# Optimization experiments

Hardware: AMD Instinct MI355X
Metric: run time of the kernel (lower is better)

Reference implementation:

```python
import math
import jax
import jax.numpy as jnp
from jax import lax

D_MODEL = 1024
BATCH = 4
SEQ = 8192
DEPTH = 1

CHUNK = 64
Q_BLOCK = 128
ATTN_WIDTH = 1024
SSM_WIDTH = 1024
MIX_WIDTH = ATTN_WIDTH + SSM_WIDTH
HEAD_DIM = 64
V_HEAD_DIM = 2 * HEAD_DIM
ATTN_HEADS = ATTN_WIDTH // V_HEAD_DIM
SSM_GROUP = 16
SSM_GROUPS = SSM_WIDTH // SSM_GROUP
SSM_STATE = 64
ROPE_THETA = 10000.0
NORM_EPS = 1e-6
MASK_VALUE = -1e30
IN_SPLITS = (ATTN_WIDTH, 2 * ATTN_WIDTH, 3 * ATTN_WIDTH, 4 * ATTN_WIDTH, 4 * ATTN_WIDTH + SSM_WIDTH)
IN_COLS = 4 * ATTN_WIDTH + 2 * SSM_WIDTH


def rms_norm(x, g):
    xf = x.astype(jnp.float32)
    y = xf * lax.rsqrt(jnp.mean(xf * xf, axis=-1, keepdims=True) + NORM_EPS)
    return (y * g.astype(jnp.float32)).astype(x.dtype)


def rope(x, cos, sin):
    half = x.shape[-1] // 2
    x1, x2 = x[..., :half], x[..., half:]
    return jnp.concatenate([x1 * cos - x2 * sin, x2 * cos + x1 * sin], axis=-1)


def diff_attention(q, k, v, lam):
    b_, h_, _, s_, d = q.shape
    nblk = s_ // Q_BLOCK
    scale = d ** -0.5
    qb = q.reshape(b_, h_, 2, nblk, Q_BLOCK, d).transpose(3, 0, 1, 2, 4, 5)
    k_chunk = jnp.arange(s_) // CHUNK

    def one_block(args):
        i, qi = args
        s = jnp.einsum('bhmqd,bhmkd->bhmqk', qi, k).astype(jnp.float32) * scale
        q_chunk = (i * Q_BLOCK + jnp.arange(Q_BLOCK)) // CHUNK
        allowed = k_chunk[None, :] <= q_chunk[:, None]
        s = jnp.where(allowed, s, MASK_VALUE)
        p = jax.nn.softmax(s, axis=-1)
        w = p[:, :, 0] - lam * p[:, :, 1]
        return jnp.einsum('bhqk,bhkv->bhqv', w.astype(v.dtype), v)

    out = lax.map(one_block, (jnp.arange(nblk), qb))
    return out.transpose(1, 0, 3, 2, 4).reshape(b_, s_, h_, v.shape[-1])


def _complex_affine_combine(e1, e2):
    a1r, a1i, b1r, b1i = e1
    a2r, a2i, b2r, b2i = e2
    ar = a2r * a1r - a2i * a1i
    ai = a2r * a1i + a2i * a1r
    br = a2r * b1r - a2i * b1i + b2r
    bi = a2r * b1i + a2i * b1r + b2i
    return (ar, ai, br, bi)


def s5_ssm(u, a_re, a_im, log_dt, b_re, b_im, c_re, c_im, d_skip):
    b_, s_, w_ = u.shape
    n_chunks = s_ // CHUNK
    f32 = jnp.float32
    uf = u.astype(f32)
    uc = uf.reshape(b_, n_chunks, CHUNK, SSM_GROUPS, SSM_GROUP).transpose(1, 0, 2, 3, 4)
    dt = jnp.exp(log_dt.astype(f32))[:, None]
    ar, ai = a_re.astype(f32), a_im.astype(f32)
    mag = jnp.exp(ar * dt)
    abar_re, abar_im = mag * jnp.cos(ai * dt), mag * jnp.sin(ai * dt)
    nr, ni = abar_re - 1.0, abar_im
    den = ar * ar + ai * ai
    f_re = (nr * ar + ni * ai) / den
    f_im = (ni * ar - nr * ai) / den
    br_, bi_ = b_re.astype(f32), b_im.astype(f32)
    bb_re = f_re[..., None] * br_ - f_im[..., None] * bi_
    bb_im = f_re[..., None] * bi_ + f_im[..., None] * br_
    cr, ci = c_re.astype(f32), c_im.astype(f32)
    a_seq_re = jnp.broadcast_to(abar_re[None, None], (1, CHUNK, SSM_GROUPS, SSM_STATE))
    a_seq_im = jnp.broadcast_to(abar_im[None, None], (1, CHUNK, SSM_GROUPS, SSM_STATE))

    def chunk_step(carry, u_c):
        prev_re, prev_im = carry
        bu_re = jnp.einsum('bcgh,gph->bcgp', u_c, bb_re)
        bu_im = jnp.einsum('bcgh,gph->bcgp', u_c, bb_im)
        acum_re, acum_im, h_re, h_im = lax.associative_scan(
            _complex_affine_combine, (a_seq_re, a_seq_im, bu_re, bu_im), axis=1)
        h_re = h_re + acum_re * prev_re[:, None] - acum_im * prev_im[:, None]
        h_im = h_im + acum_re * prev_im[:, None] + acum_im * prev_re[:, None]
        y = jnp.einsum('bcgp,ghp->bcgh', h_re, cr) - jnp.einsum('bcgp,ghp->bcgh', h_im, ci)
        return (h_re[:, -1], h_im[:, -1]), y

    init = (jnp.zeros((b_, SSM_GROUPS, SSM_STATE), f32), jnp.zeros((b_, SSM_GROUPS, SSM_STATE), f32))
    _, ys = lax.scan(chunk_step, init, uc)
    y = ys.transpose(1, 0, 2, 3, 4).reshape(b_, s_, w_)
    y = y + d_skip.astype(f32) * uf
    return y.astype(u.dtype)


def setup_inputs(seed: int = 0) -> dict:
    key = jax.random.key(seed)
    ks = jax.random.split(key, 24)
    f32 = jnp.float32

    def nrm(k, shape, scale):
        return jax.random.normal(k, shape, f32) * scale

    n_idx = jnp.arange(SSM_STATE, dtype=f32)
    gps = (DEPTH, SSM_GROUPS, SSM_STATE)
    return {
        "x": nrm(ks[0], (BATCH, SEQ, D_MODEL), 1.0),
        "c": nrm(ks[1], (BATCH, D_MODEL), 1.0),
        "w_ada": nrm(ks[2], (DEPTH, D_MODEL, 3 * D_MODEL), 0.5 * D_MODEL ** -0.5),
        "b_ada": nrm(ks[3], (DEPTH, 3 * D_MODEL), 0.02),
        "norm_g": 1.0 + nrm(ks[4], (DEPTH, D_MODEL), 0.02),
        "w_in": nrm(ks[5], (DEPTH, D_MODEL, IN_COLS), D_MODEL ** -0.5),
        "q_norm_g": 1.0 + nrm(ks[6], (DEPTH, HEAD_DIM), 0.02),
        "k_norm_g": 1.0 + nrm(ks[7], (DEPTH, HEAD_DIM), 0.02),
        "lam_q1": nrm(ks[8], (DEPTH, HEAD_DIM), 0.1),
        "lam_k1": nrm(ks[9], (DEPTH, HEAD_DIM), 0.1),
        "lam_q2": nrm(ks[10], (DEPTH, HEAD_DIM), 0.1),
        "lam_k2": nrm(ks[11], (DEPTH, HEAD_DIM), 0.1),
        "head_norm_g": 1.0 + nrm(ks[12], (DEPTH, V_HEAD_DIM), 0.02),
        "ssm_a_re": -0.5 + nrm(ks[13], gps, 0.01),
        "ssm_a_im": math.pi * n_idx + nrm(ks[14], gps, 0.01),
        "ssm_log_dt": jax.random.uniform(ks[15], (DEPTH, SSM_GROUPS), f32, math.log(1e-3), math.log(1e-1)),
        "ssm_b_re": nrm(ks[16], (DEPTH, SSM_GROUPS, SSM_STATE, SSM_GROUP), (2 * SSM_GROUP) ** -0.5),
        "ssm_b_im": nrm(ks[17], (DEPTH, SSM_GROUPS, SSM_STATE, SSM_GROUP), (2 * SSM_GROUP) ** -0.5),
        "ssm_c_re": nrm(ks[18], (DEPTH, SSM_GROUPS, SSM_GROUP, SSM_STATE), SSM_STATE ** -0.5),
        "ssm_c_im": nrm(ks[19], (DEPTH, SSM_GROUPS, SSM_GROUP, SSM_STATE), SSM_STATE ** -0.5),
        "ssm_d": nrm(ks[20], (DEPTH, SSM_WIDTH), 1.0),
        "w_glu": nrm(ks[21], (DEPTH, SSM_WIDTH, SSM_WIDTH), SSM_WIDTH ** -0.5),
        "b_glu": nrm(ks[22], (DEPTH, SSM_WIDTH), 0.02),
        "w_out": nrm(ks[23], (DEPTH, MIX_WIDTH, D_MODEL), MIX_WIDTH ** -0.5),
    }


def reference(x, c, w_ada, b_ada, norm_g, w_in, q_norm_g, k_norm_g, lam_q1, lam_k1, lam_q2, lam_k2,
              head_norm_g, ssm_a_re, ssm_a_im, ssm_log_dt, ssm_b_re, ssm_b_im, ssm_c_re, ssm_c_im,
              ssm_d, w_glu, b_glu, w_out):
    b_, s_, _ = x.shape
    f32 = jnp.float32
    pos = jnp.arange(s_, dtype=f32)
    inv_freq = 1.0 / (ROPE_THETA ** (jnp.arange(0, HEAD_DIM, 2, dtype=f32) / HEAD_DIM))
    ang = pos[:, None] * inv_freq[None, :]
    cos, sin = jnp.cos(ang).astype(x.dtype), jnp.sin(ang).astype(x.dtype)

    for l in range(DEPTH):
        lam_init = 0.8 - 0.6 * math.exp(-0.3 * l)
        mod = jax.nn.silu(c) @ w_ada[l] + b_ada[l]
        shift, scale, gate = jnp.split(mod, 3, axis=-1)
        h = rms_norm(x, norm_g[l]) * (1.0 + scale[:, None, :]) + shift[:, None, :]
        proj = h @ w_in[l]
        q, k, v, g_attn, u, g_ssm = jnp.split(proj, IN_SPLITS, axis=-1)

        q = q.reshape(b_, s_, ATTN_HEADS, 2, HEAD_DIM).transpose(0, 2, 3, 1, 4)
        k = k.reshape(b_, s_, ATTN_HEADS, 2, HEAD_DIM).transpose(0, 2, 3, 1, 4)
        v = v.reshape(b_, s_, ATTN_HEADS, V_HEAD_DIM).transpose(0, 2, 1, 3)
        q = rope(rms_norm(q, q_norm_g[l]), cos, sin)
        k = rope(rms_norm(k, k_norm_g[l]), cos, sin)
        lam = (jnp.exp(jnp.sum(lam_q1[l].astype(f32) * lam_k1[l].astype(f32)))
               - jnp.exp(jnp.sum(lam_q2[l].astype(f32) * lam_k2[l].astype(f32))) + lam_init)
        o = diff_attention(q, k, v, lam)
        o = rms_norm(o, head_norm_g[l]) * (1.0 - lam_init)
        o = o.reshape(b_, s_, ATTN_WIDTH) * jax.nn.silu(g_attn)

        y = s5_ssm(u, ssm_a_re[l], ssm_a_im[l], ssm_log_dt[l], ssm_b_re[l], ssm_b_im[l],
                   ssm_c_re[l], ssm_c_im[l], ssm_d[l])
        z = jax.nn.gelu(y)
        z = z * jax.nn.sigmoid(z @ w_glu[l] + b_glu[l])
        z = z * jax.nn.silu(g_ssm)

        mixed = jnp.concatenate([o, z], axis=-1) @ w_out[l]
        x = x + gate[:, None, :] * mixed
    return x
```

## Files before the change

kernel.hip:

```cpp
#include <hip/hip_runtime.h>
#include <hip/hip_cooperative_groups.h>
#include <cstdio>
#include <cstdint>
namespace cg = cooperative_groups;
__device__ __forceinline__ int lane_id() { int t = (int)threadIdx.x; asm volatile("" : "+v"(t)); return t & 63; }
namespace pg8 {
#define PG8_LAS __attribute__((address_space(3)))
typedef unsigned short bf16_t;
typedef short bf16x8 __attribute__((ext_vector_type(8)));
typedef float f32x4 __attribute__((ext_vector_type(4)));
typedef unsigned u32x4 __attribute__((ext_vector_type(4)));
constexpr int BM = 256, BK = 64, HALF = 128, HTB = HALF * BK * 2  , STAGE_BYTES = 8 * HTB, NXCD = 8, WGM = 8;

__host__ __device__ __forceinline__ int lds_byte(int r, int c) { const int st = (r >> 4) * 2 + (c >> 5), rr = r & 15, cc = c & 31, ob = rr * 64 + cc * 2; return st * 1024 + (ob ^ (((ob >> 9) & 1) << 5)); }
__host__ __device__ __forceinline__ void stage_rc(int b, int& R, int& C) { const int st = b / 1024, sb = b % 1024, swz = sb ^ (((sb >> 9) & 1) << 5); R = (st >> 1) * 16 + swz / 64; C = (st & 1) * 32 + (swz % 64) / 2; }
__host__ __device__ __forceinline__ int perm32(int rho) { const int n = rho >> 4, i = rho & 15; return 8 * (i >> 2) + 4 * n + (i & 3); }

struct Unit { int pm, pn; };
struct Gemm { const bf16_t* A; const bf16_t* Bt; int M, N, K; };

struct StaticOrder {
    int nM, nN, nwg, G, c;
    __host__ __device__ void init(int M, int N, int G_, int c_) { nM = M / BM; nN = N / BM; nwg = nM * nN; G = G_; c = c_; }
    __host__ __device__ bool next(int i, Unit& u) const {
// ... 22 lines not shown
    __device__ __forceinline__ void operator()(const f32x4 (&acc)[2][2][4][2], const Unit& u, int wr, int wc, int fr, int fq) const {
        const int tt = u.pn >> 2, p4 = u.pn & 3;
        const int row0 = u.pm * BM + wr * 64 + fr;
        if (tt < 2) {
            const float* gw = (tt == 0) ? qg : kg; bf16_t* dst = (tt == 0) ? Q : K; const float sc = (tt == 0) ? QSCALE : 1.0f;
            f32x4 gv[2][2];
#pragma unroll
            for (int bj = 0; bj < 2; ++bj)
#pragma unroll
                for (int n = 0; n < 2; ++n) gv[bj][n] = *(const f32x4*)(gw + bj * 32 + 8 * fq + 4 * n) * sc;
            const int hm = p4 * 4 + wc;
#pragma unroll
            for (int ai = 0; ai < 2; ++ai)
#pragma unroll
                for (int m = 0; m < 4; ++m) {
                    const int row = row0 + ai * HALF + m * 16; const int s = row & 8191;
                    f32x4 v[2][2]; float ss = 0.f;
#pragma unroll
                    for (int bj = 0; bj < 2; ++bj)
#pragma unroll
                        for (int n = 0; n < 2; ++n) { v[bj][n] = acc[ai][bj][m][n]; const f32x4 q = v[bj][n] * v[bj][n]; ss += (q[0] + q[1]) + (q[2] + q[3]); }
                    ss += __shfl_xor(ss, 16); ss += __shfl_xor(ss, 32);
                    const float rs = __builtin_amdgcn_rsqf(ss * (1.0f / 64.0f) + 1e-6f);
                    u32x4 w0, w1;
                    {
                        const f32x4 c0 = *(const f32x4*)(rope_cos + s * 32 + 8 * fq), c1 = *(const f32x4*)(rope_cos + s * 32 + 8 * fq + 4);
                        const f32x4 s0 = *(const f32x4*)(rope_sin + s * 32 + 8 * fq), s1 = *(const f32x4*)(rope_sin + s * 32 + 8 * fq + 4);
                        const f32x4 a0 = v[0][0] * rs * gv[0][0], a1 = v[0][1] * rs * gv[0][1], b0 = v[1][0] * rs * gv[1][0], b1 = v[1][1] * rs * gv[1][1];
                        const f32x4 o10 = a0 * c0 - b0 * s0, o11 = a1 * c1 - b1 * s1, o20 = b0 * c0 + a0 * s0, o21 = b1 * c1 + a1 * s1;
                        w0.x = cvt_pk_bf16(o10[0], o10[1]); w0.y = cvt_pk_bf16(o10[2], o10[3]); w0.z = cvt_pk_bf16(o11[0], o11[1]); w0.w = cvt_pk_bf16(o11[2], o11[3]);
                        w1.x = cvt_pk_bf16(o20[0], o20[1]); w1.y = cvt_pk_bf16(o20[2], o20[3]); w1.z = cvt_pk_bf16(o21[0], o21[1]); w1.w = cvt_pk_bf16(o21[2], o21[3]);
                    }
                    bf16_t* rp = dst + (size_t)row * 1024 + hm * 64 + 8 * fq;
                    *(u32x4*)(rp) = w0; *(u32x4*)(rp + 32) = w1;
                }
        } else {
#pragma unroll
            for (int ai = 0; ai < 2; ++ai)
#pragma unroll
                for (int m = 0; m < 4; ++m) {
                    const int row = row0 + ai * HALF + m * 16;
#pragma unroll
                    for (int bj = 0; bj < 2; ++bj) {
                        f32x4 v0 = acc[ai][bj][m][0], v1 = acc[ai][bj][m][1];
                        const int col = p4 * 256 + bj * HALF + wc * 32 + 8 * fq;
                        if (tt == 3 || tt == 5) {
#pragma unroll
                            for (int e = 0; e < 4; ++e) { v0[e] = silu_f(v0[e]); v1[e] = silu_f(v1[e]); }
                        }
                        u32x4 w; w.x = cvt_pk_bf16(v0[0], v0[1]); w.y = cvt_pk_bf16(v0[2], v0[3]); w.z = cvt_pk_bf16(v1[0], v1[1]); w.w = cvt_pk_bf16(v1[2], v1[3]);
                        if (tt == 4) {
                            const int b = row >> 13, s = row & 8191, g = col >> 4;
                            *(u32x4*)(UC + ((size_t)(b * 64 + g) * 8192 + s) * 16 + (col & 15)) = w;
                        } else if (tt == 2) {
                            const int b = row >> 13, s = row & 8191, hh = col >> 7, d0 = col & 127;
                            const int sp = (s & ~15) | (s & 3) | (((s >> 3) & 1) << 2) | (((s >> 2) & 1) << 3);
                            bf16_t* vt = V + ((size_t)((b * 8 + hh) * 128 + d0)) * 8192 + sp;
                            vt[0 * 8192] = (bf16_t)(w.x & 0xffffu); vt[1 * 8192] = (bf16_t)(w.x >> 16); vt[2 * 8192] = (bf16_t)(w.y & 0xffffu); vt[3 * 8192] = (bf16_t)(w.y >> 16);
                            vt[4 * 8192] = (bf16_t)(w.z & 0xffffu); vt[5 * 8192] = (bf16_t)(w.z >> 16); vt[6 * 8192] = (bf16_t)(w.w & 0xffffu); vt[7 * 8192] = (bf16_t)(w.w >> 16);
                        } else {
                            bf16_t* base = (tt == 3) ? GA : GS;
                            *(u32x4*)(base + (size_t)row * 1024 + col) = w;
                        }
                    }
                }
        }
    }
};

struct EpiGlu {
    static constexpr bool PERM = true, AFTER_DRAIN = false;
    const bf16_t* GY; const bf16_t* GS; const float* bias; bf16_t* MIX;
    __device__ __forceinline__ void operator()(const f32x4 (&acc)[2][2][4][2], const Unit& u, int wr, int wc, int fr, int fq) const {
        const int row0 = u.pm * BM + wr * 64 + fr, col0 = u.pn * BM + wc * 32 + 8 * fq;
        f32x4 bv[2][2];
#pragma unroll
        for (int bj = 0; bj < 2; ++bj)
#pragma unroll
            for (int n = 0; n < 2; ++n) bv[bj][n] = *(const f32x4*)(bias + col0 + bj * HALF + 4 * n);
#pragma unroll
        for (int ai = 0; ai < 2; ++ai)
#pragma unroll
            for (int m = 0; m < 4; ++m) {
                const int row = row0 + ai * HALF + m * 16;
#pragma unroll
                for (int bj = 0; bj < 2; ++bj) {
                    const int col = col0 + bj * HALF;
                    const u32x4 gy = *(const u32x4*)(GY + (size_t)row * 1024 + col), gs = *(const u32x4*)(GS + (size_t)row * 1024 + col);
                    const f32x4 v0 = acc[ai][bj][m][0] + bv[bj][0], v1 = acc[ai][bj][m][1] + bv[bj][1];
                    u32x4 w;
                    w.x = cvt_pk_bf16(bf_lo(gy.x) * sigmoid_f(v0[0]) * bf_lo(gs.x), bf_hi(gy.x) * sigmoid_f(v0[1]) * bf_hi(gs.x));
                    w.y = cvt_pk_bf16(bf_lo(gy.y) * sigmoid_f(v0[2]) * bf_lo(gs.y), bf_hi(gy.y) * sigmoid_f(v0[3]) * bf_hi(gs.y));
                    w.z = cvt_pk_bf16(bf_lo(gy.z) * sigmoid_f(v1[0]) * bf_lo(gs.z), bf_hi(gy.z) * sigmoid_f(v1[1]) * bf_hi(gs.z));
                    w.w = cvt_pk_bf16(bf_lo(gy.w) * sigmoid_f(v1[2]) * bf_lo(gs.w), bf_hi(gy.w) * sigmoid_f(v1[3]) * bf_hi(gs.w));
                    *(u32x4*)(MIX + (size_t)row * 2048 + 1024 + col) = w;
                }
            }
    }
};

struct EpiOut {
    static constexpr bool PERM = true, AFTER_DRAIN = false;
    const float* x; const float* mod; float* out;
    __device__ __forceinline__ void operator()(const f32x4 (&acc)[2][2][4][2], const Unit& u, int wr, int wc, int fr, int fq) const {
        const int row0 = u.pm * BM + wr * 64 + fr, col0 = u.pn * BM + wc * 32 + 8 * fq;
        const int b = (u.pm * BM) >> 13;
        f32x4 gv[2][2];
#pragma unroll
        for (int bj = 0; bj < 2; ++bj)
#pragma unroll
            for (int n = 0; n < 2; ++n) gv[bj][n] = *(const f32x4*)(mod + b * 3072 + 2048 + col0 + bj * HALF + 4 * n);
#pragma unroll
        for (int ai = 0; ai < 2; ++ai)
#pragma unroll
            for (int mh = 0; mh < 2; ++mh) {
                f32x4 xv[2][2][2];
#pragma unroll
                for (int mm = 0; mm < 2; ++mm) { const size_t off = (size_t)(row0 + ai * HALF + (2 * mh + mm) * 16) * 1024 + col0;
#pragma unroll
                    for (int bj = 0; bj < 2; ++bj)
#pragma unroll
                        for (int n = 0; n < 2; ++n) xv[mm][bj][n] = *(const f32x4*)(x + off + bj * HALF + 4 * n); }
                asm volatile("" ::: "memory");
#pragma unroll
                for (int mm = 0; mm < 2; ++mm) { const size_t off = (size_t)(row0 + ai * HALF + (2 * mh + mm) * 16) * 1024 + col0;
#pragma unroll
                    for (int bj = 0; bj < 2; ++bj)
#pragma unroll
                        for (int n = 0; n < 2; ++n) *(f32x4*)(out + off + bj * HALF + 4 * n) = xv[mm][bj][n] + gv[bj][n] * acc[ai][bj][2 * mh + mm][n]; }
                asm volatile("" ::: "memory");
            }
    }
};
template <class Epi, class Sched, bool ALIGN_EPI = false, bool SP2 = false>
__device__ __forceinline__ void gemm_phase(PG8_LAS unsigned char* lds, const Gemm g, const Sched& S, const Epi& E, const int wid) {
    const int lane = lane_id(), tid = wid * 64 + lane, wr = wid >> 2, wc = wid & 3, fr = lane & 15, fq = lane >> 4;
    const int K = g.K, nt = K / BK;
    unsigned voffA[2], voffB[2];
#pragma unroll
    for (int i = 0; i < 2; ++i) { int R, C; stage_rc(tid * 16 + i * 8192, R, C); const int Rb = Epi::PERM ? ((R & ~31) + perm32(R & 31)) : R;
        voffA[i] = (unsigned)(R * K + C) * 2u; voffB[i] = (unsigned)(Rb * K + C) * 2u; }
    const size_t kstep = (size_t)(BK * 2);
    const size_t hstep = (size_t)HALF * K * 2;
    const size_t tstep = 2 * hstep;
    const unsigned ldsw = (unsigned)wid * 1024u;
    const int aoff = lds_byte(wr * 64 + fr, fq * 8), boff = lds_byte(wc * 32 + fr, fq * 8);
#define PG8_SA(b, h) (((b) * 2 + (h)) * HTB)
#define PG8_SB(b, h) ((4 + (b) * 2 + (h)) * HTB)
#define PG8_STAGE(bufoff, gbase, voff) do { _Pragma("unroll") for (int _i = 0; _i < 2; ++_i) \
        __builtin_amdgcn_global_load_lds((const unsigned*)((const char*)(gbase) + (voff)[_i]), (PG8_LAS unsigned*)(lds + (bufoff) + ldsw + _i * 8192), 16, 0, 0); } while (0)
#define PG8_LDA(dst, b, h) do { _Pragma("unroll") for (int m = 0; m < 4; ++m) _Pragma("unroll") for (int k = 0; k < 2; ++k) dst[m][k] = *(const PG8_LAS bf16x8*)(lds + PG8_SA(b, h) + aoff + m * 2048 + k * 1024); } while (0)
#define PG8_LDB(dst, b, h) do { _Pragma("unroll") for (int n = 0; n < 2; ++n) _Pragma("unroll") for (int k = 0; k < 2; ++k) dst[n][k] = *(const PG8_LAS bf16x8*)(lds + PG8_SB(b, h) + boff + n * 2048 + k * 1024); } while (0)
#define PG8_MMA(ai, bj, At, Bt) do { __builtin_amdgcn_s_setprio(1); _Pragma("unroll") for (int m = 0; m < 4; ++m) _Pragma("unroll") for (int n = 0; n < 2; ++n) _Pragma("unroll") for (int k = 0; k < 2; ++k) \
        acc[ai][bj][m][n] = __builtin_amdgcn_mfma_f32_16x16x32_bf16(Bt[n][k], At[m][k], acc[ai][bj][m][n], 0, 0, 0); __builtin_amdgcn_s_setprio(0); } while (0)
#define PG8_WAIT_V(n) asm volatile("s_waitcnt vmcnt(" #n ")" ::: "memory")
#define PG8_WAIT_L(n) asm volatile("s_waitcnt lgkmcnt(" #n ")" ::: "memory")
#define PG8_BAR __builtin_amdgcn_s_barrier()
#define PG8_SCHED __builtin_amdgcn_sched_barrier(0)
    Unit cur, nxt; int ui = 0;
    if (!S.next(0, cur)) return;
    f32x4 acc[2][2][4][2];
#pragma unroll
    for (int a = 0; a < 2; ++a)
#pragma unroll
        for (int b = 0; b < 2; ++b)
#pragma unroll
            for (int m = 0; m < 4; ++m)
#pragma unroll
                for (int n = 0; n < 2; ++n) acc[a][b][m][n] = (f32x4){0.f, 0.f, 0.f, 0.f};
    bf16x8 At[4][2], B0[2][2], B1[2][2];
    const char* cA = (const char*)g.A + (size_t)cur.pm * tstep; const char* cB = (const char*)g.Bt + (size_t)cur.pn * tstep;
    S.a_ready(cur);
    if constexpr (SP2) {
        PG8_STAGE(PG8_SB(0, 0), cB, voffB); PG8_STAGE(PG8_SB(0, 1), cB + hstep, voffB); PG8_STAGE(PG8_SA(0, 0), cA, voffA); PG8_STAGE(PG8_SA(0, 1), cA + hstep, voffA);
        if (wr == 1) PG8_BAR;
// ... 85 lines not shown
constexpr int BATCH=4,NHEAD=16,SEQ=8192,D=64,DM=NHEAD*D,OP=2048;
constexpr int NW=8,QBLK=32,QB=QBLK*NW,KVBLK=64,NQB=SEQ/QB;
constexpr int ATTN_PITCH=DM, ATTN_UNIT_ROWS=QB;
__device__ __forceinline__ int crow(int r,int hi){return (r&3)+8*(r>>2)+4*hi;}
#define SBAR() __builtin_amdgcn_sched_barrier(0)
__device__ __forceinline__ void cmask(f32x16&p0,f32x16&p1,int jb,int qrel,int hi){
  const float NEG=-INFINITY; (void)hi;
  if(jb>(qrel>>6)){
  #pragma unroll
  for(int r=0;r<16;++r){p0[r]=NEG;p1[r]=NEG;}}
}

constexpr int NSLOT=3, SLOTB=8192, SLOTV=16384;
constexpr int LDS_K=0, LDS_V=NSLOT*SLOTB, LDS_WS=LDS_V+NSLOT*SLOTV, LDS_OST=LDS_WS+NW*64*4, LDS_BYTES=LDS_OST+NW*4096;
constexpr float C2=0.125f*1.4426950408889634f;
__device__ __forceinline__ void glds16(const void*gsrc,unsigned lds_dst){unsigned keep;
  asm volatile("s_mov_b32 %0, m0\n\ts_mov_b32 m0, %2\n\ts_nop 0\n\tglobal_load_lds_dwordx4 %1, off\n\ts_mov_b32 m0, %0":"=&s"(keep):"v"(gsrc),"s"(lds_dst):"memory");}
__device__ __forceinline__ float max3f(float a,float b,float c){float r;asm("v_max3_f32 %0, %1, %2, %3":"=v"(r):"v"(a),"v"(b),"v"(c));return r;}
__device__ __forceinline__ float max2f(float a,float b){float r;asm("v_max_f32_e32 %0, %1, %2":"=v"(r):"v"(a),"v"(b));return r;}
__device__ __forceinline__ float fadd_s(float a,float b){float r;asm("v_add_f32_e32 %0, %1, %2":"=v"(r):"v"(a),"v"(b));return r;}
__device__ __forceinline__ float fsub_s(float a,float b){float r;asm("v_sub_f32_e32 %0, %1, %2":"=v"(r):"v"(a),"v"(b));return r;}
typedef float f32x2_t __attribute__((ext_vector_type(2))); typedef __bf16 bf16x2_t __attribute__((ext_vector_type(2)));
__device__ __forceinline__ unsigned cvtpk_s(float lo,float hi){f32x2_t v={lo,hi};bf16x2_t b=__builtin_convertvector(v,bf16x2_t);return __builtin_bit_cast(unsigned,b);}
#define WAIT_BAR(N) asm volatile("s_waitcnt vmcnt(" #N ") lgkmcnt(0)\n\ts_barrier":::"memory")

__device__ __forceinline__ void qkt(f32x16&p0,f32x16&p1,const char*Kslot,const bf16x8*qr,int r32,int hi){
  const f32x16 zero16={};
  const char*kb=Kslot+hi*1024+r32*16;
  #pragma unroll
  for(int d0=0;d0<4;++d0){
    const bf16x8 b0=*reinterpret_cast<const bf16x8*>(kb+d0*2048);
    const bf16x8 b1=*reinterpret_cast<const bf16x8*>(kb+d0*2048+512);
    if(d0==0){p0=__builtin_amdgcn_mfma_f32_32x32x16_bf16(b0,qr[0],zero16,0,0,0);p1=__builtin_amdgcn_mfma_f32_32x32x16_bf16(b1,qr[0],zero16,0,0,0);}
    else{p0=__builtin_amdgcn_mfma_f32_32x32x16_bf16(b0,qr[d0],p0,0,0,0);p1=__builtin_amdgcn_mfma_f32_32x32x16_bf16(b1,qr[d0],p1,0,0,0);}}
}
typedef __attribute__((address_space(3))) const char* lds_cptr;
typedef short v4i16_t __attribute__((ext_vector_type(4)));
__device__ __forceinline__ void kload8(bf16x8*kf,lds_cptr kp){
  kf[0]=*(const __attribute__((address_space(3))) bf16x8*)(kp);      kf[1]=*(const __attribute__((address_space(3))) bf16x8*)(kp+512);
  kf[2]=*(const __attribute__((address_space(3))) bf16x8*)(kp+2048); kf[3]=*(const __attribute__((address_space(3))) bf16x8*)(kp+2560);
  kf[4]=*(const __attribute__((address_space(3))) bf16x8*)(kp+4096); kf[5]=*(const __attribute__((address_space(3))) bf16x8*)(kp+4608);
  kf[6]=*(const __attribute__((address_space(3))) bf16x8*)(kp+6144); kf[7]=*(const __attribute__((address_space(3))) bf16x8*)(kp+6656);
}
__device__ __forceinline__ void kload2(bf16x8*kf,lds_cptr kp,int j){ kf[2*j]=*(const __attribute__((address_space(3))) bf16x8*)(kp+j*2048); kf[2*j+1]=*(const __attribute__((address_space(3))) bf16x8*)(kp+j*2048+512); }
__device__ __forceinline__ s16x4 vtr(lds_cptr p){ return __builtin_bit_cast(s16x4,__builtin_amdgcn_ds_read_tr16_b64_v4i16((__attribute__((address_space(3))) v4i16_t*)p)); }
__device__ __forceinline__ float rowmax(const f32x16&p0,const f32x16&p1){
  float a=max3f(p0[0],p0[1],p1[0]),b=max3f(p0[2],p0[3],p1[1]);a=max3f(a,p1[2],p1[3]);
  #pragma unroll
  for(int r=4;r<16;r+=4){a=max3f(a,p0[r],p0[r+1]);b=max3f(b,p0[r+2],p0[r+3]);a=max3f(a,p1[r],p1[r+1]);b=max3f(b,p1[r+2],p1[r+3]);}
  const float m=max2f(a,b);
  auto rr=__builtin_amdgcn_permlane32_swap(__float_as_uint(m),__float_as_uint(m),false,false);
  return max2f(__uint_as_float(rr[0]),__uint_as_float(rr[1]));
}
__device__ __forceinline__ void pv(f32x16*o,lds_cptr vb,const int(&voff)[4],bf16x8 pa0,bf16x8 pa1,bf16x8 pa2,bf16x8 pa3){
  #pragma unroll
  for(int d0=0;d0<4;++d0){
    const bf16x8 f0=*(const __attribute__((address_space(3))) bf16x8*)(vb+voff[0]+d0*4096), f1=*(const __attribute__((address_space(3))) bf16x8*)(vb+voff[1]+d0*4096);
    const bf16x8 f2=*(const __attribute__((address_space(3))) bf16x8*)(vb+voff[2]+d0*4096), f3=*(const __attribute__((address_space(3))) bf16x8*)(vb+voff[3]+d0*4096);
    o[d0]=__builtin_amdgcn_mfma_f32_32x32x16_bf16(pa0,f0,o[d0],0,0,0);
    o[d0]=__builtin_amdgcn_mfma_f32_32x32x16_bf16(pa1,f1,o[d0],0,0,0);
    o[d0]=__builtin_amdgcn_mfma_f32_32x32x16_bf16(pa2,f2,o[d0],0,0,0);
    o[d0]=__builtin_amdgcn_mfma_f32_32x32x16_bf16(pa3,f3,o[d0],0,0,0);
  }
}

#ifndef ATTN_STORE16
#define ATTN_STORE16(p,v) (*(u32x4*)(p)=(v))
#endif
template<int THRL> __device__ __forceinline__ void attn_unit(int b,int h,int qb,const bf16*__restrict__ Q,const bf16*__restrict__ K,const bf16*__restrict__ V,bf16* O,const bf16*__restrict__ GA,const float*__restrict__ hg,const float lam,char*shm,const int wid){
  const int lane=lane_id(),r32=lane&31,hi=lane>>5;
  const long rowbase=(long)b*SEQ; const int q0=qb*QB;
  const bf16*Qw=Q+(rowbase+q0+wid*QBLK)*DM+h*D;
  const bf16*Kh=K+rowbase*DM+h*D,*Vh=V+((long)(b*8+(h>>1))*128)*SEQ;
  const unsigned lds0=(unsigned)(uintptr_t)shm;
  float*wsf=(float*)(shm+LDS_WS)+wid*64;
  const bf16*ksrc=Kh+(long)lane*DM+wid*8;
  const bf16*vsrc=Vh+(long)(8*wid+(lane>>3))*SEQ+(((lane&7)^((4*(wid&1)+(lane>>4))&7))*8);
  const unsigned kdst=lds0+LDS_K+wid*1024, vdst=lds0+LDS_V+wid*1024;
  #define DMA_K(t,slot) glds16(ksrc+(long)(t)*KVBLK*DM,(unsigned)__builtin_amdgcn_readfirstlane(kdst+(slot)))
  #define DMA_V(t,slot) do{ glds16(vsrc+(long)(t)*KVBLK,(unsigned)__builtin_amdgcn_readfirstlane(vdst+2*(slot))); glds16(vsrc+64l*SEQ+(long)(t)*KVBLK,(unsigned)__builtin_amdgcn_readfirstlane(vdst+8192+2*(slot))); }while(0)
  int voff[4];
  #pragma unroll
  for(int ks=0;ks<4;++ks)voff[ks]=r32*128+(((2*ks+hi)^((r32>>1)&7))*16);
  const char*Kbase=shm+LDS_K; bf16x8 kf[8];
  const lds_cptr shm3=(lds_cptr)shm; const lds_cptr kp0=shm3+LDS_K+hi*1024+r32*16; const lds_cptr vp0=shm3+LDS_V;
  const int NT=(q0+QB)/KVBLK;
  DMA_K(0,0);DMA_V(0,0);DMA_K(1,SLOTB);
  bf16x8 qr[4];
  #pragma unroll
  for(int d0=0;d0<4;++d0)qr[d0]=*reinterpret_cast<const bf16x8*>(&Qw[(long)r32*DM+d0*16+hi*8]);
  float l_reg=0.f;f32x16 o[4];o[0]=f32x16{};o[1]=f32x16{};o[2]=f32x16{};o[3]=f32x16{};const f32x16 zero16={};
  const int qrel=wid*QBLK;
  #define CMASK(P0,P1,t) do{int jb_=(t)-(NT-4); if(jb_>=0)cmask(P0,P1,jb_,qrel,hi);}while(0)
  bool resc=false;
  #define START(P0,P1) do{ resc=false; \
    _Pragma("unroll") for(int r=0;r<16;++r)P0[r]=__builtin_amdgcn_exp2f(P0[r]); }while(0)
  #define RESC() do{ if(resc){ asm volatile("s_waitcnt lgkmcnt(0)":::"memory"); \
      _Pragma("unroll") for(int d_=0;d_<4;++d_) _Pragma("unroll") for(int r=0;r<16;++r)o[d_][r]*=wsf[crow(r,hi)]; } }while(0)
  f32x16 pA0,pA1,pB0,pB1;
  int sl_prev=0,sl_cur=0,sl_next=SLOTB;
  #define ROT() do{sl_prev=sl_cur;sl_cur=sl_next;sl_next=(sl_next==(NSLOT-1)*SLOTB)?0:sl_next+SLOTB;}while(0)
  DMA_K(2,2*SLOTB);
  WAIT_BAR(3);
  qkt(pA0,pA1,Kbase,qr,r32,hi);asm volatile("s_nop 15\n\ts_nop 7":"+v"(pA0),"+v"(pA1));CMASK(pA0,pA1,0);
  START(pA0,pA1);
  _Pragma("unroll") for(int r=0;r<16;++r)pA1[r]=__builtin_amdgcn_exp2f(pA1[r]);
  WAIT_BAR(0);
  DMA_K(3,0);DMA_V(1,SLOTB);
  ROT();
  kload8(kf,kp0+sl_cur);
  WAIT_BAR(3);
  bf16x8 vf[8]; u32x4 pw0,pw1,pw2,pw3;
  #define PKW(P,B) cvtpk_s(P[B],P[B+1])
  #define PAF(k) __builtin_bit_cast(bf16x8,pw##k)
  #define VFR(i) vf[i]
  #define PIN(x) asm volatile("":"+v"(x))
  #define MX3(a,b,c) __builtin_fmaxf(__builtin_fmaxf((a),(b)),(c))
  #define GAPA(MF,A0,A1,A2,A3,W0,W1,PW) do{ MF; sacc+=A0; sacc+=A1; sacc+=A2; sacc+=A3; PIN(sacc); W0; W1; PIN(PW); SBAR(); }while(0)
  #define EX(v) __builtin_amdgcn_exp2f(v)
  #define GAPB(MF,RL,X,B) do{ MF; RL; X[B]=EX(X[B]); X[B+1]=EX(X[B+1]); PIN(X); SBAR(); }while(0)
  #define VRD(i) do{ vf[i]=*(const __attribute__((address_space(3))) bf16x8*)(vp_+voff[(i)&3]+((i)>>2)*4096); }while(0)
  #define VRD2(i) do{ vf[i]=*(const __attribute__((address_space(3))) bf16x8*)(vp_+voff[(i)&3]+(((i)>>2)+2)*4096); }while(0)
  #define KRD(G,j) do{ if(G){ kload2(kf,kp0+sl_next,j); SBAR(); } }while(0)
  #define STEP(C0,C1,P0,P1,t,GK,GV,GL) do{ SBAR(); \
    const lds_cptr vp_=vp0+2*sl_prev; \
    VRD(0); SBAR(); float sacc=(P0[0]+P0[1]); \
    GAPA(C0=__builtin_amdgcn_mfma_f32_32x32x16_bf16(kf[0],qr[0],zero16,0,0,0), P0[2],P0[3],P0[4],P0[5],     pw0[0]=PKW(P0,0), pw0[1]=PKW(P0,2), pw0); \
    VRD(4); SBAR(); GAPA(C1=__builtin_amdgcn_mfma_f32_32x32x16_bf16(kf[1],qr[0],zero16,0,0,0), P0[6],P0[7],P0[8],P0[9],     pw0[2]=PKW(P0,4), pw0[3]=PKW(P0,6), pw0); \
    VRD(1); SBAR(); GAPA(C0=__builtin_amdgcn_mfma_f32_32x32x16_bf16(kf[2],qr[1],C0,0,0,0),   P0[10],P0[11],P0[12],P0[13], pw1[0]=PKW(P0,8), pw1[1]=PKW(P0,10), pw1); \
    VRD(5); SBAR(); GAPA(C1=__builtin_amdgcn_mfma_f32_32x32x16_bf16(kf[3],qr[1],C1,0,0,0),   P0[14],P0[15],P1[0],P1[1],   pw1[2]=PKW(P0,12),pw1[3]=PKW(P0,14), pw1); \
    VRD(2); SBAR(); GAPA(C0=__builtin_amdgcn_mfma_f32_32x32x16_bf16(kf[4],qr[2],C0,0,0,0),   P1[2],P1[3],P1[4],P1[5],     pw2[0]=PKW(P1,0), pw2[1]=PKW(P1,2), pw2); \
    VRD(6); SBAR(); GAPA(C1=__builtin_amdgcn_mfma_f32_32x32x16_bf16(kf[5],qr[2],C1,0,0,0),   P1[6],P1[7],P1[8],P1[9],     pw2[2]=PKW(P1,4), pw2[3]=PKW(P1,6), pw2); \
    VRD(3); SBAR(); GAPA(C0=__builtin_amdgcn_mfma_f32_32x32x16_bf16(kf[6],qr[3],C0,0,0,0),   P1[10],P1[11],P1[12],P1[13], pw3[0]=PKW(P1,8), pw3[1]=PKW(P1,10), pw3); \
    VRD(7); SBAR(); GAPA(C1=__builtin_amdgcn_mfma_f32_32x32x16_bf16(kf[7],qr[3],C1,0,0,0),   P1[14],P1[15],0.f,0.f,       pw3[2]=PKW(P1,12),pw3[3]=PKW(P1,14), pw3); \
    l_reg+=sacc; \
    if(GK){DMA_K((t)+3,sl_cur);} if(GV){DMA_V((t)+1,sl_next);} \
    CMASK(C0,C1,t); \
    SBAR(); \
    GAPB(o[0]=__builtin_amdgcn_mfma_f32_32x32x16_bf16(PAF(0),VFR(0),o[0],0,0,0), VRD2(0), C0,0); \
    GAPB(o[1]=__builtin_amdgcn_mfma_f32_32x32x16_bf16(PAF(0),VFR(4),o[1],0,0,0), VRD2(4), C0,2); \
    KRD(GL,0); GAPB(o[0]=__builtin_amdgcn_mfma_f32_32x32x16_bf16(PAF(1),VFR(1),o[0],0,0,0), VRD2(1), C0,4); \
    KRD(GL,1); GAPB(o[1]=__builtin_amdgcn_mfma_f32_32x32x16_bf16(PAF(1),VFR(5),o[1],0,0,0), VRD2(5), C0,6); \
    KRD(GL,2); GAPB(o[0]=__builtin_amdgcn_mfma_f32_32x32x16_bf16(PAF(2),VFR(2),o[0],0,0,0), VRD2(2), C0,8); \
    KRD(GL,3); GAPB(o[1]=__builtin_amdgcn_mfma_f32_32x32x16_bf16(PAF(2),VFR(6),o[1],0,0,0), VRD2(6), C0,10); \
    GAPB(o[0]=__builtin_amdgcn_mfma_f32_32x32x16_bf16(PAF(3),VFR(3),o[0],0,0,0), VRD2(3), C0,12); \
    GAPB(o[1]=__builtin_amdgcn_mfma_f32_32x32x16_bf16(PAF(3),VFR(7),o[1],0,0,0), VRD2(7), C0,14); \
    GAPB(o[2]=__builtin_amdgcn_mfma_f32_32x32x16_bf16(PAF(0),VFR(0),o[2],0,0,0), (void)0, C1,0); \
    GAPB(o[3]=__builtin_amdgcn_mfma_f32_32x32x16_bf16(PAF(0),VFR(4),o[3],0,0,0), (void)0, C1,2); \
    GAPB(o[2]=__builtin_amdgcn_mfma_f32_32x32x16_bf16(PAF(1),VFR(1),o[2],0,0,0), (void)0, C1,4); \
    GAPB(o[3]=__builtin_amdgcn_mfma_f32_32x32x16_bf16(PAF(1),VFR(5),o[3],0,0,0), (void)0, C1,6); \
    GAPB(o[2]=__builtin_amdgcn_mfma_f32_32x32x16_bf16(PAF(2),VFR(2),o[2],0,0,0), (void)0, C1,8); \
    GAPB(o[3]=__builtin_amdgcn_mfma_f32_32x32x16_bf16(PAF(2),VFR(6),o[3],0,0,0), (void)0, C1,10); \
    GAPB(o[2]=__builtin_amdgcn_mfma_f32_32x32x16_bf16(PAF(3),VFR(3),o[2],0,0,0), (void)0, C1,12); \
    GAPB(o[3]=__builtin_amdgcn_mfma_f32_32x32x16_bf16(PAF(3),VFR(7),o[3],0,0,0), (void)0, C1,14); \
    }while(0)
  int t=1;
  #undef CMASK
  #define CMASK(P0,P1,t) do{}while(0)
  for(;t+5<NT;t+=2){
    STEP(pB0,pB1,pA0,pA1,t,true,true,true);     WAIT_BAR(3); RESC(); ROT();
    STEP(pA0,pA1,pB0,pB1,t+1,true,true,true);   WAIT_BAR(3); RESC(); ROT();
  }
  #undef CMASK
  #define CMASK(P0,P1,t) do{int jb_=(t)-(NT-4); if(jb_>=0)cmask(P0,P1,jb_,qrel,hi);}while(0)
  #define ENDW(tt) do{ if((tt)+3<NT){WAIT_BAR(3);} else if((tt)+2<NT){WAIT_BAR(2);} else {WAIT_BAR(0);} }while(0)
  for(;t+1<NT;t+=2){
    STEP(pB0,pB1,pA0,pA1,t,(t+3<NT),(t+1<NT),(t+1<NT));       ENDW(t);   RESC(); ROT();
    STEP(pA0,pA1,pB0,pB1,t+1,(t+4<NT),(t+2<NT),(t+2<NT));     ENDW(t+1); RESC(); ROT();
  }
  STEP(pB0,pB1,pA0,pA1,NT-1,false,false,false); RESC();
  { float sacc=pB0[0]+pB0[1]; _Pragma("unroll") for(int r=2;r<16;++r)sacc+=pB0[r]; _Pragma("unroll") for(int r=0;r<16;++r)sacc+=pB1[r]; l_reg+=sacc;
    pw0=(u32x4){PKW(pB0,0),PKW(pB0,2),PKW(pB0,4),PKW(pB0,6)};pw1=(u32x4){PKW(pB0,8),PKW(pB0,10),PKW(pB0,12),PKW(pB0,14)};pw2=(u32x4){PKW(pB1,0),PKW(pB1,2),PKW(pB1,4),PKW(pB1,6)};pw3=(u32x4){PKW(pB1,8),PKW(pB1,10),PKW(pB1,12),PKW(pB1,14)};
    SBAR(); pv(o,vp0+2*sl_cur,voff,PAF(0),PAF(1),PAF(2),PAF(3)); }
  #undef PKW
  #undef PAF
  #undef VFR
  #undef PIN
  #undef MX3
  #undef GAPA
  #undef GAPB
  #undef EX
  #undef VRD
  #undef KRD
  #undef STEP
  #undef ENDW
  {auto rr=__builtin_amdgcn_permlane32_swap(__float_as_uint(l_reg),__float_as_uint(l_reg),false,false);l_reg=__uint_as_float(rr[0])+__uint_as_float(rr[1]);}
  if(hi==0)wsf[32+r32]=l_reg;asm volatile("s_waitcnt lgkmcnt(0)":::"memory");
  float rli[16];
  #pragma unroll
  for(int r=0;r<16;++r)rli[r]=__builtin_amdgcn_rcpf(wsf[32+crow(r,hi)]);
  const long grow0=rowbase+q0+wid*QBLK;
  bf16*Ow=O+grow0*(long)OP+(h>>1)*128;
  { bf16*stg=(bf16*)(shm+LDS_OST)+wid*2048;
    if((h&1)==0){
    #pragma unroll
    for(int ps=0;ps<2;++ps){
      #pragma unroll
      for(int r=0;r<16;++r){const int orow=crow(r,hi);
        #pragma unroll
        for(int d0=0;d0<2;++d0)stg[orow*64+d0*32+r32]=__float2bfloat16(o[2*ps+d0][r]*rli[r]);}
      asm volatile("s_waitcnt lgkmcnt(0)":::"memory");
      #pragma unroll
      for(int i=0;i<4;++i){const int row=i*8+(lane>>3),ch=lane&7; const u32x4 v=*(const u32x4*)(stg+row*64+ch*8); ATTN_STORE16(Ow+(long)row*OP+ps*64+ch*8,v);}
      asm volatile("s_waitcnt lgkmcnt(0)":::"memory");
    }
    }else{
    float dd[2][4][8]; const int ch=lane&7;
    #pragma unroll
    for(int ps=0;ps<2;++ps){
      #pragma unroll
      for(int r=0;r<16;++r){const int orow=crow(r,hi);
        #pragma unroll
        for(int d0=0;d0<2;++d0)stg[orow*64+d0*32+r32]=__float2bfloat16(o[2*ps+d0][r]*rli[r]);}
      asm volatile("s_waitcnt lgkmcnt(0)":::"memory");
      #pragma unroll
      for(int i=0;i<4;++i){const int row=i*8+(lane>>3); const u32x4 v=*(const u32x4*)(stg+row*64+ch*8); const u32x4 z=*(const u32x4*)(Ow+(long)row*OP+ps*64+ch*8);
        #pragma unroll
        for(int q=0;q<4;++q){ dd[ps][i][2*q]=__builtin_bit_cast(float,z[q]<<16)-lam*__builtin_bit_cast(float,v[q]<<16); dd[ps][i][2*q+1]=__builtin_bit_cast(float,z[q]&0xffff0000u)-lam*__builtin_bit_cast(float,v[q]&0xffff0000u); } }
      asm volatile("s_waitcnt lgkmcnt(0)":::"memory");
    }
    float rs[4];
    #pragma unroll
    for(int i=0;i<4;++i){ float ss=0.f;
      #pragma unroll
      for(int ps=0;ps<2;++ps)
        #pragma unroll
// ... 249 lines not shown
        const int kc = it / 48, cc = it % 48, kq = lane_id() >> 4, col = cc * 64 + (lane_id() & 15) * 4;
        f32x4 a0 = {0.f, 0.f, 0.f, 0.f}, a1 = a0, a2 = a0, a3 = a0;
#pragma unroll 8
        for (int kk = 0; kk < 32; ++kk) { const int k = kc * 128 + kq * 32 + kk; const f32x4 w = *(const f32x4*)(F.w_ada + (size_t)k * 3072 + col);
            a0 += w * pg8::silu_f(F.c[k]); a1 += w * pg8::silu_f(F.c[1024 + k]); a2 += w * pg8::silu_f(F.c[2048 + k]); a3 += w * pg8::silu_f(F.c[3072 + k]); }
#pragma unroll
        for (int e = 0; e < 4; ++e) { a0[e] += __shfl_xor(a0[e], 16); a0[e] += __shfl_xor(a0[e], 32); a1[e] += __shfl_xor(a1[e], 16); a1[e] += __shfl_xor(a1[e], 32);
            a2[e] += __shfl_xor(a2[e], 16); a2[e] += __shfl_xor(a2[e], 32); a3[e] += __shfl_xor(a3[e], 16); a3[e] += __shfl_xor(a3[e], 32); }
        if (kq == 0) { float* pp = F.MODP + (size_t)kc * 12288 + col; *(f32x4*)(pp) = a0; *(f32x4*)(pp + 3072) = a1; *(f32x4*)(pp + 6144) = a2; *(f32x4*)(pp + 9216) = a3; }
    }
}
__device__ __forceinline__ void p0_rest(Frame& F) {
    for (int u = F.vcu; u < 4 * NGRP; u += F.G) p0_ssm_tables(F, u >> 2, u & 3);
    __syncthreads();
    LAS float* scr = (LAS float*)(F.lds + RING_OFF + F.wave * 16384);
    const int gw = F.vcu * NWAVES + F.wave, NGW = F.G * NWAVES;
    if (F.vcu == 0 && F.wave == 0) { const int l_ = lane_id(); F.HGS[l_] = F.hg[l_] * (1.0f - LAM_INIT); F.HGS[64 + l_] = F.hg[64 + l_] * (1.0f - LAM_INIT); }
    for (int idx = (F.vcu * NWAVES + F.wave) * 64 + lane_id(); idx < 8192 * 32; idx += F.G * 512) {
        const int pos = idx >> 5, i = idx & 31;
        const float inv = 1.0f / powf(10000.0f, (float)(2 * i) / 64.0f);
        const float angf = (float)pos * inv;
        double rev = (double)angf * 0.15915494309189535; rev -= rint(rev);
        const float a = (float)(rev * 6.283185307179586);
        F.ROPE[idx] = cosf(a); F.ROPE[8192 * 32 + idx] = sinf(a);
    }
    constexpr int I_IN = 16 * 192, I_GLU = 16 * 32, I_OUT = 32 * 32;
    for (int it = gw; it < I_IN + I_GLU + I_OUT; it += NGW) {
        int r = it;
        if (r < I_IN) { const int kb = r / 192, nb = r % 192; p0_transpose_item(F.w_in, 1024, NPROJ, F.WIN, 64 * kb, win_src_col(32 * nb), 32 * nb, scr, lane_id()); continue; } r -= I_IN;
        if (r < I_GLU) { const int kb = r / 32, nb = r % 32; p0_transpose_item(F.w_glu, 1024, 1024, F.WGLU, 64 * kb, 32 * nb, 32 * nb, scr, lane_id()); continue; } r -= I_GLU;
        { const int kb = r / 32, nb = r % 32; p0_transpose_item(F.w_out, 2048, 1024, F.WOUT, 64 * kb, 32 * nb, 32 * nb, scr, lane_id()); }
    }
}

__device__ __forceinline__ void p0b_rows(Frame& F) {
    LAS float* modl = (LAS float*)(F.lds);
    for (int q = (F.wave * 64 + lane_id()); q < 3072; q += 512) { const int b = q / 768, c4 = (q % 768) * 4;
        f32x4 v = *(const f32x4*)(F.b_ada + c4);
#pragma unroll
        for (int kc = 0; kc < 8; ++kc) v += *(const f32x4*)(F.MODP + (size_t)kc * 12288 + b * 3072 + c4);
        *(LAS f32x4*)(modl + b * 3072 + c4) = v;
        if (F.vcu == 0) *(f32x4*)(F.MOD + b * 3072 + c4) = v; }
    __syncthreads();
    const int gw = F.vcu * NWAVES + F.wave, NGW = F.G * NWAVES;
    for (int blk = gw; blk < M / 16; blk += NGW) {
        const int m0 = blk * 16, b = m0 >> 13;
        f32x4 g[4], sh[4], sc[4];
#pragma unroll
        for (int j = 0; j < 4; ++j) { const int col = 4 * lane_id() + 256 * j; g[j] = *(const f32x4*)(F.norm_g + col);
            sh[j] = *(const LAS f32x4*)(modl + b * 3072 + col); sc[j] = *(const LAS f32x4*)(modl + b * 3072 + 1024 + col) + 1.0f; g[j] = g[j] * sc[j]; }
        f32x4 v[4], nx[4];
        { const f32x4* xr = (const f32x4*)(F.x + (size_t)m0 * DM) + lane_id();
#pragma unroll
          for (int j = 0; j < 4; ++j) nx[j] = xr[64 * j]; }
        for (int i = 0; i < 16; ++i) {
            const int m = m0 + i; float s = 0.f;
#pragma unroll
            for (int j = 0; j < 4; ++j) { v[j] = nx[j]; s += (v[j].x * v[j].x + v[j].y * v[j].y) + (v[j].z * v[j].z + v[j].w * v[j].w); }
            if (i + 1 < 16) { const f32x4* xr = (const f32x4*)(F.x + (size_t)(m + 1) * DM) + lane_id();
#pragma unroll
                for (int j = 0; j < 4; ++j) nx[j] = xr[64 * j]; }
            const float rstd = __builtin_amdgcn_rsqf(wave_sum(s) * (1.0f / DM) + NORM_EPS);
            unsigned long long* o8 = (unsigned long long*)(F.XN + (size_t)m * DM) + lane_id();
#pragma unroll
            for (int j = 0; j < 4; ++j) { const f32x4 h = v[j] * rstd * g[j] + sh[j];
                o8[64 * j] = (unsigned long long)pk2(h.x, h.y) | ((unsigned long long)pk2(h.z, h.w) << 32); }
        }
    }
    __syncthreads();
}

__device__ __forceinline__ int crow16(int r, int hi) { return (r & 3) + 8 * (r >> 2) + 4 * hi; }
constexpr int SSM_UB = 0, SSM_UBB = 33792, SSM_HL = 67584, SSM_HP = 100352, SSM_EX = 117760;
static_assert(SSM_EX + 4096 <= RING_BYTES, "SSM LDS map");
__device__ __forceinline__ void ssm_unit(Frame& F, int b, int g) {
    LAS float* HL = (LAS float*)(F.lds + SSM_HL);
    LAS bf16* YT = (LAS bf16*)(F.lds + SSM_HL);
    LAS bf16* HP = (LAS bf16*)(F.lds + SSM_HP);
    LAS float* EX = (LAS float*)(F.lds + SSM_EX);
    const bf16* Uc = F.UC + (size_t)(b * 64 + g) * 8192 * 16;
    const bf16* TTg = F.TT + (size_t)g * 65536; const bf16* WSg = F.WS + (size_t)g * 32768; const bf16* WOg = F.WOT + (size_t)g * 32768;
    bf16* GYb = F.GY + (size_t)b * SEQ * DM + g * 16;
    const int tid = (F.wave * 64 + lane_id()), lane = lane_id(), w = F.wave, r = lane & 31, h = lane >> 5;
    const f32x2v a16 = F.A16[g * 64 + lane], a128 = F.A128[g * 64 + lane];
    float car = 0.f, cai = 0.f;
    bf16x8 wsf[16];
    { const bf16* wf0 = WSg + (size_t)((w & 3) * 16) * 512 + lane * 8;
#pragma unroll
      for (int j = 0; j < 16; ++j) wsf[j] = *(const bf16x8*)(wf0 + j * 512); }
    v4u pre[4];
#pragma unroll
    for (int i = 0; i < 4; ++i) pre[i] = *(const v4u*)(Uc + (size_t)(tid + i * 512) * 8);
#pragma unroll
    for (int i = 0; i < 4; ++i) { const int q = tid + i * 512; *(LAS v4u*)(F.lds + SSM_UB + (q >> 5) * 528 + (q & 31) * 16) = pre[i]; }
    for (int seg = 0; seg < 8; ++seg) {
        LAS unsigned char* UB = F.lds + SSM_UB + (seg & 1) * SSM_UBB;
        if (seg + 1 < 8) {
#pragma unroll
            for (int i = 0; i < 4; ++i) pre[i] = *(const v4u*)(Uc + (size_t)(seg + 1) * 16384 + (size_t)(tid + i * 512) * 8);
        }
        __syncthreads();
        {
            const int mb = w >> 2, nb = w & 3;
            f32x16 acc0 = {}, acc1 = {};
            const bf16* wf = WSg + (size_t)(nb * 16) * 512 + lane * 8;
            const LAS unsigned char* ua = UB + (mb * 32 + r) * 528 + h * 16;
#pragma unroll
            for (int j = 0; j < 16; j += 2) {
                const bf16x8 a0 = *(const LAS bf16x8*)(ua + j * 32), a1 = *(const LAS bf16x8*)(ua + j * 32 + 32);
                acc0 = __builtin_amdgcn_mfma_f32_32x32x16_bf16(a0, wsf[j], acc0, 0, 0, 0);
                acc1 = __builtin_amdgcn_mfma_f32_32x32x16_bf16(a1, wsf[j + 1], acc1, 0, 0, 0);
            }
#pragma unroll
            for (int i = 0; i < 16; ++i) HL[(mb * 32 + crow16(i, h)) * 128 + nb * 32 + r] = acc0[i] + acc1[i];
// ... 157 lines not shown
```

Baseline: 1.512 ms.

## Store V row-major and read it transposed via ds_read_b64_tr_b16

The V projection epilogue now writes V row-major with one vectorized store, replacing the transposed layout that needed eight scattered 2-byte global stores per fragment. The attention kernel loads V tiles row-major into LDS and uses the LDS transpose-read instruction to build MFMA B operands, removing the precomputed swizzled offsets. Separately, residual x reads in the output epilogue and the norm prologue become nontemporal loads. The trade is a new LDS addressing scheme and an extra wait and barrier in the final PV step, plus a possible risk of LDS bank conflicts.

```diff
diff --git a/kernel.hip b/kernel.hip
--- a/kernel.hip
+++ b/kernel.hip
@@ -98,14 +98,8 @@
                         if (tt == 4) {
                             const int b = row >> 13, s = row & 8191, g = col >> 4;
                             *(u32x4*)(UC + ((size_t)(b * 64 + g) * 8192 + s) * 16 + (col & 15)) = w;
-                        } else if (tt == 2) {
-                            const int b = row >> 13, s = row & 8191, hh = col >> 7, d0 = col & 127;
-                            const int sp = (s & ~15) | (s & 3) | (((s >> 3) & 1) << 2) | (((s >> 2) & 1) << 3);
-                            bf16_t* vt = V + ((size_t)((b * 8 + hh) * 128 + d0)) * 8192 + sp;
-                            vt[0 * 8192] = (bf16_t)(w.x & 0xffffu); vt[1 * 8192] = (bf16_t)(w.x >> 16); vt[2 * 8192] = (bf16_t)(w.y & 0xffffu); vt[3 * 8192] = (bf16_t)(w.y >> 16);
-                            vt[4 * 8192] = (bf16_t)(w.z & 0xffffu); vt[5 * 8192] = (bf16_t)(w.z >> 16); vt[6 * 8192] = (bf16_t)(w.w & 0xffffu); vt[7 * 8192] = (bf16_t)(w.w >> 16);
                         } else {
-                            bf16_t* base = (tt == 3) ? GA : GS;
+                            bf16_t* base = (tt == 2) ? V : (tt == 3) ? GA : GS;
                             *(u32x4*)(base + (size_t)row * 1024 + col) = w;
                         }
                     }
@@ -166,7 +160,7 @@
 #pragma unroll
                     for (int bj = 0; bj < 2; ++bj)
 #pragma unroll
-                        for (int n = 0; n < 2; ++n) xv[mm][bj][n] = *(const f32x4*)(x + off + bj * HALF + 4 * n); }
+                        for (int n = 0; n < 2; ++n) xv[mm][bj][n] = __builtin_nontemporal_load((const f32x4*)(x + off + bj * HALF + 4 * n)); }
                 asm volatile("" ::: "memory");
 #pragma unroll
                 for (int mm = 0; mm < 2; ++mm) { const size_t off = (size_t)(row0 + ai * HALF + (2 * mh + mm) * 16) * 1024 + col0;
@@ -358,15 +352,20 @@
   auto rr=__builtin_amdgcn_permlane32_swap(__float_as_uint(m),__float_as_uint(m),false,false);
   return max2f(__uint_as_float(rr[0]),__uint_as_float(rr[1]));
 }
-__device__ __forceinline__ void pv(f32x16*o,lds_cptr vb,const int(&voff)[4],bf16x8 pa0,bf16x8 pa1,bf16x8 pa2,bf16x8 pa3){
+__device__ __forceinline__ void pv(f32x16*o,int vb,bf16x8 pa0,bf16x8 pa1,bf16x8 pa2,bf16x8 pa3){
   #pragma unroll
-  for(int d0=0;d0<4;++d0){
-    const bf16x8 f0=*(const __attribute__((address_space(3))) bf16x8*)(vb+voff[0]+d0*4096), f1=*(const __attribute__((address_space(3))) bf16x8*)(vb+voff[1]+d0*4096);
-    const bf16x8 f2=*(const __attribute__((address_space(3))) bf16x8*)(vb+voff[2]+d0*4096), f3=*(const __attribute__((address_space(3))) bf16x8*)(vb+voff[3]+d0*4096);
-    o[d0]=__builtin_amdgcn_mfma_f32_32x32x16_bf16(pa0,f0,o[d0],0,0,0);
-    o[d0]=__builtin_amdgcn_mfma_f32_32x32x16_bf16(pa1,f1,o[d0],0,0,0);
-    o[d0]=__builtin_amdgcn_mfma_f32_32x32x16_bf16(pa2,f2,o[d0],0,0,0);
-    o[d0]=__builtin_amdgcn_mfma_f32_32x32x16_bf16(pa3,f3,o[d0],0,0,0);
+  for(int d0=0;d0<4;++d0){s16x4 lo[4],hi[4];
+    #pragma unroll
+    for(int ks=0;ks<4;++ks){
+      asm volatile("ds_read_b64_tr_b16 %0,%1 offset:%c2":"=&v"(lo[ks]):"v"(vb),"i"(d0*4096+ks*1024):"memory");
+      asm volatile("ds_read_b64_tr_b16 %0,%1 offset:%c2":"=&v"(hi[ks]):"v"(vb),"i"(d0*4096+ks*1024+512):"memory");}
+    asm volatile("s_waitcnt lgkmcnt(0)":::"memory");SBAR();
+    #define PK(k) (bf16x8){lo[k][0],lo[k][1],lo[k][2],lo[k][3],hi[k][0],hi[k][1],hi[k][2],hi[k][3]}
+    o[d0]=__builtin_amdgcn_mfma_f32_32x32x16_bf16(pa0,PK(0),o[d0],0,0,0);
+    o[d0]=__builtin_amdgcn_mfma_f32_32x32x16_bf16(pa1,PK(1),o[d0],0,0,0);
+    o[d0]=__builtin_amdgcn_mfma_f32_32x32x16_bf16(pa2,PK(2),o[d0],0,0,0);
+    o[d0]=__builtin_amdgcn_mfma_f32_32x32x16_bf16(pa3,PK(3),o[d0],0,0,0);
+    #undef PK
   }
 }
 
@@ -377,19 +376,17 @@
   const int lane=lane_id(),r32=lane&31,hi=lane>>5;
   const long rowbase=(long)b*SEQ; const int q0=qb*QB;
   const bf16*Qw=Q+(rowbase+q0+wid*QBLK)*DM+h*D;
-  const bf16*Kh=K+rowbase*DM+h*D,*Vh=V+((long)(b*8+(h>>1))*128)*SEQ;
+  const bf16*Kh=K+rowbase*DM+h*D,*Vh=V+rowbase*DM+(h>>1)*128;
   const unsigned lds0=(unsigned)(uintptr_t)shm;
   float*wsf=(float*)(shm+LDS_WS)+wid*64;
   const bf16*ksrc=Kh+(long)lane*DM+wid*8;
-  const bf16*vsrc=Vh+(long)(8*wid+(lane>>3))*SEQ+(((lane&7)^((4*(wid&1)+(lane>>4))&7))*8);
+  const bf16*vsrc=Vh+(long)(16*(wid&3)+(lane>>2))*DM+(wid>>2)*32+(lane&3)*8;
   const unsigned kdst=lds0+LDS_K+wid*1024, vdst=lds0+LDS_V+wid*1024;
   #define DMA_K(t,slot) glds16(ksrc+(long)(t)*KVBLK*DM,(unsigned)__builtin_amdgcn_readfirstlane(kdst+(slot)))
-  #define DMA_V(t,slot) do{ glds16(vsrc+(long)(t)*KVBLK,(unsigned)__builtin_amdgcn_readfirstlane(vdst+2*(slot))); glds16(vsrc+64l*SEQ+(long)(t)*KVBLK,(unsigned)__builtin_amdgcn_readfirstlane(vdst+8192+2*(slot))); }while(0)
-  int voff[4];
-  #pragma unroll
-  for(int ks=0;ks<4;++ks)voff[ks]=r32*128+(((2*ks+hi)^((r32>>1)&7))*16);
+  #define DMA_V(t,slot) do{ glds16(vsrc+(long)(t)*KVBLK*DM,(unsigned)__builtin_amdgcn_readfirstlane(vdst+2*(slot))); glds16(vsrc+64+(long)(t)*KVBLK*DM,(unsigned)__builtin_amdgcn_readfirstlane(vdst+8192+2*(slot))); }while(0)
+  const int vb0=(int)(lds0+LDS_V)+((lane>>4)&1)*32+(lane&3)*8+(4*hi+((lane&15)>>2))*64;
   const char*Kbase=shm+LDS_K; bf16x8 kf[8];
-  const lds_cptr shm3=(lds_cptr)shm; const lds_cptr kp0=shm3+LDS_K+hi*1024+r32*16; const lds_cptr vp0=shm3+LDS_V;
+  const lds_cptr shm3=(lds_cptr)shm; const lds_cptr kp0=shm3+LDS_K+hi*1024+r32*16; const lds_cptr vp0=shm3+LDS_V+((lane>>4)&1)*32+(lane&3)*8+(4*hi+((lane&15)>>2))*64;
   const int NT=(q0+QB)/KVBLK;
   DMA_K(0,0);DMA_V(0,0);DMA_K(1,SLOTB);
   bf16x8 qr[4];
@@ -416,17 +413,17 @@
   ROT();
   kload8(kf,kp0+sl_cur);
   WAIT_BAR(3);
-  bf16x8 vf[8]; u32x4 pw0,pw1,pw2,pw3;
+  s16x4 vlo[8],vhi[8]; u32x4 pw0,pw1,pw2,pw3;
   #define PKW(P,B) cvtpk_s(P[B],P[B+1])
   #define PAF(k) __builtin_bit_cast(bf16x8,pw##k)
-  #define VFR(i) vf[i]
+  #define VFR(i) (bf16x8){vlo[i][0],vlo[i][1],vlo[i][2],vlo[i][3],vhi[i][0],vhi[i][1],vhi[i][2],vhi[i][3]}
   #define PIN(x) asm volatile("":"+v"(x))
   #define MX3(a,b,c) __builtin_fmaxf(__builtin_fmaxf((a),(b)),(c))
   #define GAPA(MF,A0,A1,A2,A3,W0,W1,PW) do{ MF; sacc+=A0; sacc+=A1; sacc+=A2; sacc+=A3; PIN(sacc); W0; W1; PIN(PW); SBAR(); }while(0)
   #define EX(v) __builtin_amdgcn_exp2f(v)
   #define GAPB(MF,RL,X,B) do{ MF; RL; X[B]=EX(X[B]); X[B+1]=EX(X[B+1]); PIN(X); SBAR(); }while(0)
-  #define VRD(i) do{ vf[i]=*(const __attribute__((address_space(3))) bf16x8*)(vp_+voff[(i)&3]+((i)>>2)*4096); }while(0)
-  #define VRD2(i) do{ vf[i]=*(const __attribute__((address_space(3))) bf16x8*)(vp_+voff[(i)&3]+(((i)>>2)+2)*4096); }while(0)
+  #define VRD(i) do{ vlo[i]=vtr(vp_+(((i)>>2)*4096+((i)&3)*1024)); vhi[i]=vtr(vp_+(((i)>>2)*4096+((i)&3)*1024+512)); }while(0)
+  #define VRD2(i) do{ vlo[i]=vtr(vp_+((((i)>>2)+2)*4096+((i)&3)*1024)); vhi[i]=vtr(vp_+((((i)>>2)+2)*4096+((i)&3)*1024+512)); }while(0)
   #define KRD(G,j) do{ if(G){ kload2(kf,kp0+sl_next,j); SBAR(); } }while(0)
   #define STEP(C0,C1,P0,P1,t,GK,GV,GL) do{ SBAR(); \
     const lds_cptr vp_=vp0+2*sl_prev; \
@@ -477,7 +474,7 @@
   STEP(pB0,pB1,pA0,pA1,NT-1,false,false,false); RESC();
   { float sacc=pB0[0]+pB0[1]; _Pragma("unroll") for(int r=2;r<16;++r)sacc+=pB0[r]; _Pragma("unroll") for(int r=0;r<16;++r)sacc+=pB1[r]; l_reg+=sacc;
     pw0=(u32x4){PKW(pB0,0),PKW(pB0,2),PKW(pB0,4),PKW(pB0,6)};pw1=(u32x4){PKW(pB0,8),PKW(pB0,10),PKW(pB0,12),PKW(pB0,14)};pw2=(u32x4){PKW(pB1,0),PKW(pB1,2),PKW(pB1,4),PKW(pB1,6)};pw3=(u32x4){PKW(pB1,8),PKW(pB1,10),PKW(pB1,12),PKW(pB1,14)};
-    SBAR(); pv(o,vp0+2*sl_cur,voff,PAF(0),PAF(1),PAF(2),PAF(3)); }
+    SBAR(); pv(o,vb0+2*sl_cur,PAF(0),PAF(1),PAF(2),PAF(3)); }
   #undef PKW
   #undef PAF
   #undef VFR
@@ -833,14 +830,14 @@
         f32x4 v[4], nx[4];
         { const f32x4* xr = (const f32x4*)(F.x + (size_t)m0 * DM) + lane_id();
 #pragma unroll
-          for (int j = 0; j < 4; ++j) nx[j] = xr[64 * j]; }
+          for (int j = 0; j < 4; ++j) nx[j] = __builtin_nontemporal_load(xr + 64 * j); }
         for (int i = 0; i < 16; ++i) {
             const int m = m0 + i; float s = 0.f;
 #pragma unroll
             for (int j = 0; j < 4; ++j) { v[j] = nx[j]; s += (v[j].x * v[j].x + v[j].y * v[j].y) + (v[j].z * v[j].z + v[j].w * v[j].w); }
             if (i + 1 < 16) { const f32x4* xr = (const f32x4*)(F.x + (size_t)(m + 1) * DM) + lane_id();
 #pragma unroll
-                for (int j = 0; j < 4; ++j) nx[j] = xr[64 * j]; }
+                for (int j = 0; j < 4; ++j) nx[j] = __builtin_nontemporal_load(xr + 64 * j); }
             const float rstd = __builtin_amdgcn_rsqf(wave_sum(s) * (1.0f / DM) + NORM_EPS);
             unsigned long long* o8 = (unsigned long long*)(F.XN + (size_t)m * DM) + lane_id();
 #pragma unroll
```

After: 1.497 ms. No clear change (-1.0%).
